# Optimization experiments

Measured on AMD Instinct MI355X. Metric: run time of the kernel, lower is better.

Reference implementation:

```python
import jax, jax.numpy as jnp
from jax import lax

D_MODEL = 1024
BATCH = 16
SEQ = 2048
DEPTH = 1

MEM_LEN = 256
EPS = 1e-6
NEG_INF = -1e30
CONV_WIDTH = 512
CONV_KERNEL = 31
NSA_HEADS = 8
HEAD_DIM = 64
NSA_WIDTH = NSA_HEADS * HEAD_DIM
NSA_KV_GROUPS = 2
HEADS_PER_GROUP = NSA_HEADS // NSA_KV_GROUPS
KV_WIDTH = NSA_KV_GROUPS * HEAD_DIM
MIX_WIDTH = CONV_WIDTH + NSA_WIDTH
ROT_DIM = HEAD_DIM // 4
ROPE_THETA = 500000.0
CMP_BLOCK = 32
CMP_STRIDE = 16
CMP_HIDDEN = 128
SEL_BLOCK = 64
N_SELECT = 16
N_LOCAL_SEL = 2
FORCED_SCORE = 1e9
WINDOW = 512
WIN_Q_BLOCK = 128
SEL_Q_CHUNK = 32
MEM_HEADS = 4
MEM_HEAD_DIM = D_MODEL // MEM_HEADS
PEER_HEADS = 8
PEER_KEYS = 128
PEER_EXPERTS = PEER_KEYS * PEER_KEYS
PEER_QDIM = 256
PEER_HALF = PEER_QDIM // 2
PEER_TOPK = 16
PEER_TOKEN_CHUNK = 128
IN_SIZES = [CONV_WIDTH, CONV_WIDTH, NSA_WIDTH,
            KV_WIDTH, KV_WIDTH, KV_WIDTH, KV_WIDTH, KV_WIDTH, KV_WIDTH,
            3 * NSA_HEADS]
IN_COLS = sum(IN_SIZES)
IN_SPLITS = [sum(IN_SIZES[:i + 1]) for i in range(len(IN_SIZES) - 1)]


def rmsnorm(x, g):
    xf = x.astype(jnp.float32)
    y = xf * lax.rsqrt(jnp.mean(xf * xf, axis=-1, keepdims=True) + EPS)
    return (y * g.astype(jnp.float32)).astype(x.dtype)


def layernorm(x, g, b):
    xf = x.astype(jnp.float32)
    mu = jnp.mean(xf, axis=-1, keepdims=True)
    var = jnp.mean(jnp.square(xf - mu), axis=-1, keepdims=True)
    y = (xf - mu) * lax.rsqrt(var + EPS) * g.astype(jnp.float32) + b.astype(jnp.float32)
    return y.astype(x.dtype)


def masked_softmax(s, mask):
    s = jnp.where(mask, s.astype(jnp.float32), NEG_INF)
    return jax.nn.softmax(s, axis=-1) * mask


def partial_rope(x, positions):
    half = ROT_DIM // 2
    inv = ROPE_THETA ** (-(jnp.arange(half, dtype=jnp.float32) * 2.0 / ROT_DIM))
    ang = positions.astype(jnp.float32)[..., None] * inv
    cos = jnp.cos(ang)[:, :, None, :]
    sin = jnp.sin(ang)[:, :, None, :]
    xr = x[..., :ROT_DIM].astype(jnp.float32)
    x1, x2 = xr[..., :half], xr[..., half:]
    rot = jnp.concatenate([x1 * cos - x2 * sin, x2 * cos + x1 * sin], axis=-1).astype(x.dtype)
    return jnp.concatenate([rot, x[..., ROT_DIM:]], axis=-1)


def conformer_conv(a, b, w_dw, b_dw, ln_g, ln_b):
    u = a * jax.nn.sigmoid(b)
    y = lax.conv_general_dilated(
        u, w_dw[:, None, :], window_strides=(1,), padding=[(CONV_KERNEL - 1, 0)],
        dimension_numbers=('NWC', 'WIO', 'NWC'), feature_group_count=CONV_WIDTH)
    y = layernorm(y + b_dw, ln_g, ln_b)
    return jax.nn.silu(y)


def compress_tokens(kv, pos_emb, w1, b1, w2, b2):
    B, T, G, dh = kv.shape
    n_cmp = (T - CMP_BLOCK) // CMP_STRIDE + 1
    idx = jnp.arange(n_cmp)[:, None] * CMP_STRIDE + jnp.arange(CMP_BLOCK)[None, :]
    blk = kv[:, idx] + pos_emb[:, None, :]
    blk = blk.transpose(0, 1, 3, 2, 4).reshape(B, n_cmp, G, CMP_BLOCK * dh)
    hdn = jax.nn.gelu(blk @ w1 + b1)
    return hdn @ w2 + b2


def nsa_mixer(q, k_c, v_c, k_s, v_s, k_w, v_w, gate_logits, positions,
              cmp_pos, cmp_w1, cmp_b1, cmp_w2, cmp_b2):
    B, T = q.shape[:2]
    G, Hg, dh = NSA_KV_GROUPS, HEADS_PER_GROUP, HEAD_DIM
    scale = dh ** -0.5
    t_idx = jnp.arange(T)
    kvr = lambda t: t.reshape(B, T, G, dh)
    k_c, v_c, k_s, v_s, k_w, v_w = map(kvr, (k_c, v_c, k_s, v_s, k_w, v_w))

    qg = q.reshape(B, T, G, Hg, dh)
    kc = compress_tokens(k_c, cmp_pos[0], cmp_w1[0], cmp_b1[0], cmp_w2[0], cmp_b2[0])
    vc = compress_tokens(v_c, cmp_pos[1], cmp_w1[1], cmp_b1[1], cmp_w2[1], cmp_b2[1])
    n_cmp = kc.shape[1]
    c_start = jnp.arange(n_cmp) * CMP_STRIDE
    s_c = jnp.einsum('btghd,bcgd->bghtc', qg, kc) * scale
    p_c = masked_softmax(s_c, (c_start + CMP_BLOCK - 1)[None, :] <= t_idx[:, None])
    o_cmp = jnp.einsum('bghtc,bcgd->btghd', p_c.astype(vc.dtype), vc)

    n_blk = T // SEL_BLOCK
    s_start = jnp.arange(n_blk) * SEL_BLOCK
    overlap = ((c_start[:, None] <= s_start[None, :] + SEL_BLOCK - 1)
               & (c_start[:, None] + CMP_BLOCK - 1 >= s_start[None, :])).astype(jnp.float32)
    imp = jnp.einsum('bghtc,cs->bgts', p_c, overlap)
    cur = t_idx // SEL_BLOCK
    blk = jnp.arange(n_blk)
    valid = blk[None, :] <= cur[:, None]
    dist = cur[:, None] - blk[None, :]
    forced = (blk[None, :] == 0) | ((dist >= 0) & (dist < N_LOCAL_SEL))
    imp = jnp.where(forced, FORCED_SCORE, jnp.where(valid, imp, -1.0))
    n_sel = min(N_SELECT, n_blk)
    _, sel_idx = lax.top_k(imp, n_sel)

    q_r = partial_rope(q.reshape(B, T, NSA_HEADS, dh), positions).reshape(B, T, G, Hg, dh)
    k_s = partial_rope(k_s, positions)
    k_w = partial_rope(k_w, positions)

    k_blocks = k_s.reshape(B, n_blk, SEL_BLOCK, G, dh).transpose(0, 3, 1, 2, 4)
    v_blocks = v_s.reshape(B, n_blk, SEL_BLOCK, G, dh).transpose(0, 3, 1, 2, 4)
    b_ix = jnp.arange(B)[:, None, None, None]
    g_ix = jnp.arange(G)[None, :, None, None]
    n_keys_sel = n_sel * SEL_BLOCK

    def sel_chunk(ci):
        s0 = ci * SEL_Q_CHUNK
        qc = lax.dynamic_slice_in_dim(q_r, s0, SEL_Q_CHUNK, axis=1)
        ic = lax.dynamic_slice_in_dim(sel_idx, s0, SEL_Q_CHUNK, axis=2)
        kg = k_blocks[b_ix, g_ix, ic].reshape(B, G, SEL_Q_CHUNK, n_keys_sel, dh)
        vg = v_blocks[b_ix, g_ix, ic].reshape(B, G, SEL_Q_CHUNK, n_keys_sel, dh)
        kpos = (ic[..., None] * SEL_BLOCK + jnp.arange(SEL_BLOCK)).reshape(B, G, SEL_Q_CHUNK, n_keys_sel)
        qpos = s0 + jnp.arange(SEL_Q_CHUNK)
        s = jnp.einsum('bqghd,bgqkd->bghqk', qc, kg) * scale
        p = masked_softmax(s, (kpos <= qpos[None, None, :, None])[:, :, None])
        return jnp.einsum('bghqk,bgqkd->bqghd', p.astype(vg.dtype), vg)

    o_slc = lax.map(sel_chunk, jnp.arange(T // SEL_Q_CHUNK))
    o_slc = jnp.moveaxis(o_slc, 0, 1).reshape(B, T, G, Hg, dh)

    k_pad = jnp.pad(k_w, ((0, 0), (WINDOW, 0), (0, 0), (0, 0)))
    v_pad = jnp.pad(v_w, ((0, 0), (WINDOW, 0), (0, 0), (0, 0)))
    band = WINDOW + WIN_Q_BLOCK

    def win_block(bi):
        s0 = bi * WIN_Q_BLOCK
        qb = lax.dynamic_slice_in_dim(q_r, s0, WIN_Q_BLOCK, axis=1)
        kb = lax.dynamic_slice_in_dim(k_pad, s0, band, axis=1)
        vb = lax.dynamic_slice_in_dim(v_pad, s0, band, axis=1)
        kpos = s0 - WINDOW + jnp.arange(band)
        qpos = s0 + jnp.arange(WIN_Q_BLOCK)
        mask = ((kpos[None, :] <= qpos[:, None]) & (kpos[None, :] > qpos[:, None] - WINDOW)
                & (kpos[None, :] >= 0))
        s = jnp.einsum('bqghd,bkgd->bghqk', qb, kb) * scale
        p = masked_softmax(s, mask)
        return jnp.einsum('bghqk,bkgd->bqghd', p.astype(vb.dtype), vb)

    o_win = lax.map(win_block, jnp.arange(T // WIN_Q_BLOCK))
    o_win = jnp.moveaxis(o_win, 0, 1).reshape(B, T, G, Hg, dh)

    g = jax.nn.sigmoid(gate_logits).reshape(B, T, G, Hg, 3)
    out = g[..., 0:1] * o_cmp + g[..., 1:2] * o_slc + g[..., 2:3] * o_win
    return out.reshape(B, T, NSA_WIDTH)


def memory_attention(hn, mem_n, w_q, w_k, w_v, w_o):
    B, T, D = hn.shape
    M = mem_n.shape[1]
    q = (hn @ w_q).reshape(B, T, MEM_HEADS, MEM_HEAD_DIM)
    k = (mem_n @ w_k).reshape(B, M, MEM_HEADS, MEM_HEAD_DIM)
    v = (mem_n @ w_v).reshape(B, M, MEM_HEADS, MEM_HEAD_DIM)
    s = jnp.einsum('bthd,bmhd->bhtm', q, k).astype(jnp.float32) * (MEM_HEAD_DIM ** -0.5)
    p = jax.nn.softmax(s, axis=-1).astype(v.dtype)
    o = jnp.einsum('bhtm,bmhd->bthd', p, v).reshape(B, T, D)
    return o @ w_o


def peer(hn, w_q, sub_keys, u_emb, v_emb):
    B, T, D = hn.shape
    q = (hn @ w_q).reshape(B, T, PEER_HEADS, 2, PEER_HALF)
    s = jnp.einsum('bthpd,hpkd->bthpk', q, sub_keys).astype(jnp.float32)
    s_top, i_top = lax.top_k(s, PEER_TOPK)
    cand = s_top[..., 0, :, None] + s_top[..., 1, None, :]
    cand_idx = i_top[..., 0, :, None] * PEER_KEYS + i_top[..., 1, None, :]
    n_cand = PEER_TOPK * PEER_TOPK
    best, pos = lax.top_k(cand.reshape(B, T, PEER_HEADS, n_cand), PEER_TOPK)
    experts = jnp.take_along_axis(cand_idx.reshape(B, T, PEER_HEADS, n_cand), pos, axis=-1)
    gates = jax.nn.softmax(best, axis=-1).astype(hn.dtype)
    n_tok = B * T
    n_ret = PEER_HEADS * PEER_TOPK
    xs = hn.reshape(n_tok // PEER_TOKEN_CHUNK, PEER_TOKEN_CHUNK, D)
    es = experts.reshape(n_tok // PEER_TOKEN_CHUNK, PEER_TOKEN_CHUNK, n_ret)
    gs = gates.reshape(n_tok // PEER_TOKEN_CHUNK, PEER_TOKEN_CHUNK, n_ret)

    def chunk(args):
        xc, ec, gc = args
        u = u_emb[ec]
        a = jax.nn.gelu(jnp.einsum('nd,nkd->nk', xc, u))
        return jnp.einsum('nk,nkd->nd', gc * a, v_emb[ec])

    y = lax.map(chunk, (xs, es, gs))
    return y.reshape(B, T, D)


def setup_inputs(seed: int = 0) -> dict:
    key = jax.random.key(seed)
    ks = jax.random.split(key, 32)
    L, D = DEPTH, D_MODEL
    nrm = lambda k, shape, sc: jax.random.normal(k, shape, jnp.float32) * sc
    gain = lambda k, shape: 1.0 + 0.02 * jax.random.normal(k, shape, jnp.float32)
    return {
        "x": nrm(ks[0], (BATCH, SEQ, D), 1.0),
        "mem": nrm(ks[1], (BATCH, MEM_LEN, D), 1.0),
        "positions": jnp.broadcast_to(jnp.arange(SEQ, dtype=jnp.int32), (BATCH, SEQ)),
        "mix_norm_g": gain(ks[2], (L, D)),
        "w_in": nrm(ks[3], (L, D, IN_COLS), D ** -0.5),
        "conv_dw_w": nrm(ks[4], (L, CONV_KERNEL, CONV_WIDTH), CONV_KERNEL ** -0.5),
        "conv_dw_b": nrm(ks[5], (L, CONV_WIDTH), 0.02),
        "conv_ln_g": gain(ks[6], (L, CONV_WIDTH)),
        "conv_ln_b": nrm(ks[7], (L, CONV_WIDTH), 0.02),
        "cmp_pos": nrm(ks[8], (L, 2, CMP_BLOCK, HEAD_DIM), 0.02),
        "cmp_w1": nrm(ks[9], (L, 2, CMP_BLOCK * HEAD_DIM, CMP_HIDDEN), (CMP_BLOCK * HEAD_DIM) ** -0.5),
        "cmp_b1": nrm(ks[10], (L, 2, CMP_HIDDEN), 0.02),
# ... rest of the reference not shown
```

## Files before the change

### kernel.hip

```cpp
#include <hip/hip_runtime.h>
#include <hip/hip_bf16.h>
#include <hip/hip_cooperative_groups.h>
#include <cstdio>
#include <cstdint>
namespace cg = cooperative_groups;

#ifndef COOP_MODE
#define COOP_MODE 1
#endif

typedef __attribute__((ext_vector_type(8))) short bf16x8;
typedef __attribute__((ext_vector_type(4))) short bf16x4;
typedef __attribute__((ext_vector_type(4))) float f32x4;
typedef unsigned short u16;

#define DEVI __device__ __forceinline__

constexpr int Bn = 16, T = 2048, D = 1024, NTOK = Bn * T, LDP = 2336;
constexpr int C_Q = 1024, C_KC = 1536, C_VC = 1664, C_KS = 1792, C_VS = 1920, C_KW = 2048, C_VW = 2176, C_GATE = 2304;
constexpr int SMEM_BYTES = 73728;
constexpr int LDA = 1088;
constexpr int LDHF = 1056;
constexpr int LDPQ = 2112;
constexpr int LDW1 = 2112;
constexpr int LDT = 2112;
constexpr int NPHASE = 11;

struct Params {
  const float* x; const float* mem; const int* pos; const float* mix_g; const float* w_in;
  const float* conv_w; const float* conv_b; const float* ln_g; const float* ln_b;
  const float* cmp_pos; const float* cmp_w1; const float* cmp_b1; const float* cmp_w2; const float* cmp_b2;
  const float* w_out; const float* memq_g; const float* memkv_g; const float* w_mq; const float* w_mk;
  const float* w_mv; const float* w_mo; const float* peer_g; const float* peer_wq; const float* peer_sk;
  const float* peer_u; const float* peer_v; const float* final_g;
  float* out;
  u16* hn; u16* proj; u16* mix; float* h; u16* vts; u16* vtw; u16* memn; u16* memk; u16* memvt;
  u16* winT; u16* woutT; u16* wmqT; u16* wmkT; u16* wmvT; u16* wmoT; u16* wpqT; u16* subk; u16* w1T; u16* w2T;
  float* biasp; float* rope; u16* hdn; u16* kc; u16* vcT; float* ssq1; float* ssq2;
  int* experts; float* gates; unsigned char* ub8; unsigned char* vb8; float* uscale; float* vscale; u16* qm; u16* pq;
  unsigned* bar;
};

DEVI int launder(int x) { asm volatile("" : "+v"(x)); return x; }
DEVI u16 f2bf(float f) {
  unsigned u = __float_as_uint(f);
  u += 0x7fffu + ((u >> 16) & 1u);
  return (u16)(u >> 16);
}
DEVI float bf2f(u16 h) { return __uint_as_float(((unsigned)h) << 16); }
DEVI unsigned pack2(float a, float b) { return (unsigned)f2bf(a) | ((unsigned)f2bf(b) << 16); }
DEVI float wave_sum(float v) {
#pragma unroll
  for (int o = 32; o; o >>= 1) v += __shfl_xor(v, o);
  return v;
}
DEVI float sigmoidf_(float x) { return 1.f / (1.f + __expf(-x)); }
DEVI float gelu_tanh(float x) {
  float u = 0.7978845608028654f * (x + 0.044715f * x * x * x);
  return 0.5f * x * (1.f + tanhf(u));
// ... 48 lines not shown
    const float4* p1 = (const float4*)(src + (size_t)(has1 ? r1 : r0) * 1024) + lane * 4;
    float4 v[2][4];
#pragma unroll
    for (int i = 0; i < 4; ++i) { v[0][i] = p0[i]; v[1][i] = p1[i]; }
    float mx[2];
#pragma unroll
    for (int q = 0; q < 2; ++q) {
      float m = 0.f;
#pragma unroll
      for (int i = 0; i < 4; ++i)
        m = fmaxf(m, fmaxf(fmaxf(fabsf(v[q][i].x), fabsf(v[q][i].y)), fmaxf(fabsf(v[q][i].z), fabsf(v[q][i].w))));
      mx[q] = m;
    }
#pragma unroll
    for (int o = 32; o; o >>= 1) { mx[0] = fmaxf(mx[0], __shfl_xor(mx[0], o)); mx[1] = fmaxf(mx[1], __shfl_xor(mx[1], o)); }
#pragma unroll
    for (int q = 0; q < 2; ++q) {
      if (q == 1 && !has1) break;
      const int r = q ? r1 : r0;
      const float sc = mx[q] > 0.f ? 224.f / mx[q] : 1.f;
      if (lane == 0) inv_scale[r] = mx[q] > 0.f ? mx[q] * (1.f / 224.f) : 1.f;
      uint4 o4;
      o4.x = pk4_fp8(v[q][0].x * sc, v[q][0].y * sc, v[q][0].z * sc, v[q][0].w * sc);
      o4.y = pk4_fp8(v[q][1].x * sc, v[q][1].y * sc, v[q][1].z * sc, v[q][1].w * sc);
      o4.z = pk4_fp8(v[q][2].x * sc, v[q][2].y * sc, v[q][2].z * sc, v[q][2].w * sc);
      o4.w = pk4_fp8(v[q][3].x * sc, v[q][3].y * sc, v[q][3].z * sc, v[q][3].w * sc);
      ((uint4*)(dst + (size_t)r * 1024))[lane] = o4;
    }
  }
}

DEVI void rownorm_bf16(const float* __restrict__ src, const float* __restrict__ g, u16* __restrict__ dst,
                       int rows, int gw, int nw, int lane) {
  for (int r = gw; r < rows; r += nw) {
    const float4* pr = (const float4*)(src + (size_t)r * D);
    float4 v[4];
    float ss = 0.f;
#pragma unroll
    for (int i = 0; i < 4; ++i) {
      v[i] = pr[lane + 64 * i];
      ss += v[i].x * v[i].x + v[i].y * v[i].y + v[i].z * v[i].z + v[i].w * v[i].w;
    }
    ss = wave_sum(ss);
    const float rstd = rsqrtf(ss * (1.f / D) + 1e-6f);
#pragma unroll
    for (int i = 0; i < 4; ++i) {
      const float4 gg = ((const float4*)g)[lane + 64 * i];
      uint2 pk;
      pk.x = pack2(v[i].x * rstd * gg.x, v[i].y * rstd * gg.y);
      pk.y = pack2(v[i].z * rstd * gg.z, v[i].w * rstd * gg.w);
      *(uint2*)(dst + (size_t)r * LDA + (size_t)(lane + 64 * i) * 4) = pk;
    }
  }
}

DEVI void phase0(const Params& p) {
  const int tid = launder(threadIdx.x), lane = tid & 63;
  const int gtid = blockIdx.x * 256 + tid, gsz = gridDim.x * 256;
  const int gw = gtid >> 6, nw = gsz >> 6;
  rownorm_bf16(p.x, p.mix_g, p.hn, NTOK, gw, nw, lane);
  rownorm_bf16(p.mem, p.memkv_g, p.memn, Bn * 256, gw, nw, lane);
  tconv(p.w_in, 1024, 2328, p.winT, 2432, LDA, nullptr, gtid, gsz);
  tconv(p.w_out, 1024, 1024, p.woutT, 1024, LDA, nullptr, gtid, gsz);
  tconv(p.w_mq, 1024, 1024, p.wmqT, 1024, LDA, p.memq_g, gtid, gsz);
  tconv(p.w_mk, 1024, 1024, p.wmkT, 1024, LDA, nullptr, gtid, gsz);
  tconv(p.w_mv, 1024, 1024, p.wmvT, 1024, LDA, nullptr, gtid, gsz);
  tconv(p.w_mo, 1024, 1024, p.wmoT, 1024, LDA, nullptr, gtid, gsz);
  tconv(p.peer_wq, 1024, 2048, p.wpqT, 2048, LDA, p.peer_g, gtid, gsz);
  tconv(p.cmp_w1, 2048, 128, p.w1T, 128, LDW1, nullptr, gtid, gsz);
  tconv(p.cmp_w1 + 2048 * 128, 2048, 128, p.w1T + 128 * LDW1, 128, LDW1, nullptr, gtid, gsz);
  tconv(p.cmp_w2, 128, 64, p.w2T, 128, 128, nullptr, gtid, gsz);
  tconv(p.cmp_w2 + 128 * 64, 128, 64, p.w2T + 128 * 128, 128, 128, nullptr, gtid, gsz);
  conv_flat(p.peer_sk, p.subk, (size_t)16 * 128 * 128 / 8, gtid, gsz);
  for (int it = gtid; it < NTOK * 8; it += gsz) {
    const int tok = it >> 3, i = it & 7;
    const float inv = (i == 0) ? 1.000000000e+00f : (i == 1) ? 1.939227432e-01f : (i == 2) ? 3.760603070e-02f : (i == 3) ? 7.292664610e-03f : (i == 4) ? 1.414213562e-03f : (i == 5) ? 2.742481884e-04f : (i == 6) ? 5.318295734e-05f : 1.031338525e-05f;
    const float ang = (float)p.pos[tok] * inv;
    float sv, cv;
    sincosf(ang, &sv, &cv);
    p.rope[tok * 16 + i] = cv;
    p.rope[tok * 16 + 8 + i] = sv;
  }
  for (int o = gw; o < 256; o += nw) {
    const int ty = o >> 7, n = o & 127;
    float s = 0.f;
    for (int k = lane; k < 2048; k += 64)
      s += p.cmp_pos[ty * 2048 + k] * p.cmp_w1[((size_t)ty * 2048 + k) * 128 + n];
    s = wave_sum(s);
    if (lane == 0) p.biasp[o] = s + p.cmp_b1[o];
  }
  for (int it = gtid; it < NTOK; it += gsz) { p.ssq1[it] = 0.f; p.ssq2[it] = 0.f; }
}

template <bool DB, class AF>
DEVI void gemm_mainloop(int tid, u16* sA, u16* sB, AF af, const u16* __restrict__ Bt, int ldb, int m0, int n0, int nk,
                        f32x4 (&acc)[4][4]) {
  const int lane = tid & 63, w = tid >> 6;
  const int wm = w >> 1, wn = w & 1, col = lane & 15, quad = lane >> 4;
#pragma unroll
  for (int i = 0; i < 4; ++i)
#pragma unroll
    for (int j = 0; j < 4; ++j) acc[i][j] = f32x4{0.f, 0.f, 0.f, 0.f};
  uint4 ra0, ra1, ra2, ra3, rb0, rb1, rb2, rb3;
  const int lrow = tid >> 3, lkc = (tid & 7) << 3;
  const u16* bbase = Bt + (size_t)(n0 + lrow) * ldb + lkc;
#define GL_(R, i, kk)                                                     \
  R##a##i = *(const uint4*)af(m0 + lrow + 32 * i, (kk) + lkc);            \
  R##b##i = *(const uint4*)(bbase + (size_t)(32 * i) * ldb + (kk));
#define SS_(R, i, off)                                                    \
  *(uint4*)(sA + (off) + (lrow + 32 * i) * 72 + lkc) = R##a##i;           \
  *(uint4*)(sB + (off) + (lrow + 32 * i) * 72 + lkc) = R##b##i;
#define GL4_(R, kk) GL_(R, 0, kk) GL_(R, 1, kk) GL_(R, 2, kk) GL_(R, 3, kk)
#define SS4_(R, off) SS_(R, 0, off) SS_(R, 1, off) SS_(R, 2, off) SS_(R, 3, off)
#define COMPUTE_(cur)                                                                                                   \
  _Pragma("unroll") for (int ks = 0; ks < 2; ++ks) {                                                                    \
    bf16x8 fa[4], fb[4];                                                                                                \
    _Pragma("unroll") for (int mi = 0; mi < 4; ++mi)                                                                    \
      fa[mi] = *(const bf16x8*)(sA + (cur) + (wm * 64 + 16 * mi + col) * 72 + 32 * ks + 8 * quad);                      \
// ... 258 lines not shown
DEVI void phase3(const Params& p, unsigned char* smem) {
  u16* sA = (u16*)smem; u16* sB = sA + 128 * 72;
#pragma unroll 1
  for (int tile = blockIdx.x; tile < 64; tile += gridDim.x) {
    GEMM_LANE_VARS
    const int ty = tile >> 5, mt = tile & 31;
    const int m0 = mt * 128;
    f32x4 acc[4][4];
    gemm_mainloop<true>(tid, sA, sB, ARow{p.hdn + (size_t)ty * 4096 * 128, 128}, p.w2T + (size_t)ty * 128 * 128, 128, m0, 0, 2, acc);
    if (wn == 0) {
#pragma unroll
      for (int mi = 0; mi < 4; ++mi) {
        const int m = m0 + 16 * mi + wm * 64 + col;
        const int bg = m >> 7, c = m & 127;
#pragma unroll
        for (int ni = 0; ni < 4; ++ni) {
          const int n = 16 * ni + 4 * quad;
          const f32x4 v = acc[ni][mi];
          const float4 bb = *(const float4*)(p.cmp_b2 + ty * 64 + n);
          const float o0 = v[0] + bb.x, o1 = v[1] + bb.y, o2 = v[2] + bb.z, o3 = v[3] + bb.w;
          if (ty == 0) {
            uint2 pk; pk.x = pack2(o0, o1); pk.y = pack2(o2, o3);
            *(uint2*)(p.kc + (size_t)m * 64 + n) = pk;
          } else {
            u16* dst = p.vcT + ((size_t)bg * 64 + n) * 128 + c;
            dst[0] = f2bf(o0); dst[128] = f2bf(o1); dst[256] = f2bf(o2); dst[384] = f2bf(o3);
          }
        }
      }
    }
  }
}

template <int DH, int NQ, int LDK, int LDV, class MaskF>
DEVI void attn_tile(const u16* sK, const u16* sVt, const bf16x8 (&qf)[NQ][DH / 32], f32x4 (&o)[NQ][DH / 16],
                    float (&m)[NQ], float (&l)[NQ], float c2, int lane, MaskF valid) {
  const int col = lane & 15, quad = lane >> 4;
  f32x4 s[NQ][4];
#pragma unroll
  for (int kt = 0; kt < 4; ++kt) {
#pragma unroll
    for (int qt = 0; qt < NQ; ++qt) s[qt][kt] = f32x4{0.f, 0.f, 0.f, 0.f};
#pragma unroll
    for (int ks = 0; ks < DH / 32; ++ks) {
      const bf16x8 kf = *(const bf16x8*)(sK + (16 * kt + col) * LDK + 32 * ks + 8 * quad);
#pragma unroll
      for (int qt = 0; qt < NQ; ++qt) s[qt][kt] = mfma16(kf, qf[qt][ks], s[qt][kt]);
    }
  }
  bf16x8 pb[NQ][2];
#pragma unroll
  for (int qt = 0; qt < NQ; ++qt) {
    float mx = -1e30f;
#pragma unroll
    for (int kt = 0; kt < 4; ++kt)
#pragma unroll
      for (int r = 0; r < 4; ++r) {
        const bool v = valid(qt, 16 * kt + 4 * quad + r);
        const float sv = v ? s[qt][kt][r] : -1e30f;
        s[qt][kt][r] = sv;
        mx = fmaxf(mx, sv);
      }
    mx = fmaxf(mx, __shfl_xor(mx, 16));
    mx = fmaxf(mx, __shfl_xor(mx, 32));
    const float mn = fmaxf(m[qt], mx);
    const float alpha = fexp2((m[qt] - mn) * c2);
    m[qt] = mn;
    float ps = 0.f;
#pragma unroll
    for (int kt = 0; kt < 4; ++kt)
#pragma unroll
      for (int r = 0; r < 4; ++r) {
        const float sv = s[qt][kt][r];
        const float pv = (sv > -1e29f) ? fexp2((sv - mn) * c2) : 0.f;
        ps += pv;
        s[qt][kt][r] = pv;
      }
    l[qt] = l[qt] * alpha + ps;
#pragma unroll
    for (int dt = 0; dt < DH / 16; ++dt) o[qt][dt] *= alpha;
#pragma unroll
    for (int kk = 0; kk < 2; ++kk) {
      union { bf16x8 v; unsigned u[4]; } cv;
      cv.u[0] = pack2(s[qt][2 * kk][0], s[qt][2 * kk][1]);
      cv.u[1] = pack2(s[qt][2 * kk][2], s[qt][2 * kk][3]);
      cv.u[2] = pack2(s[qt][2 * kk + 1][0], s[qt][2 * kk + 1][1]);
      cv.u[3] = pack2(s[qt][2 * kk + 1][2], s[qt][2 * kk + 1][3]);
      pb[qt][kk] = cv.v;
    }
  }
#pragma unroll
  for (int dt = 0; dt < DH / 16; ++dt) {
#pragma unroll
    for (int kk = 0; kk < 2; ++kk) {
      union { bf16x8 v; uint2 h[2]; } cv;
      cv.h[0] = *(const uint2*)(sVt + (16 * dt + col) * LDV + 32 * kk + 4 * quad);
      cv.h[1] = *(const uint2*)(sVt + (16 * dt + col) * LDV + 32 * kk + 16 + 4 * quad);
#pragma unroll
      for (int qt = 0; qt < NQ; ++qt) o[qt][dt] = mfma16(cv.v, pb[qt][kk], o[qt][dt]);
    }
  }
}

DEVI void phase_nsa(const Params& p, unsigned char* smem) {
  u16* sK = (u16*)smem;
  u16* sVt = (u16*)(smem + 18432);
  float* impH = (float*)(smem + 35840);
  float* impT = (float*)(smem + 52736);
  unsigned* selm = (unsigned*)(smem + 56960);
  const float c2 = 0.125f * 1.4426950408889634f;
#pragma unroll 1
  for (int tile = blockIdx.x; tile < 2048; tile += gridDim.x) {
    const int tid = launder(threadIdx.x), lane = tid & 63, w = tid >> 6, col = lane & 15, quad = lane >> 4;
    const int qtile = 63 - (tile >> 5), bg = tile & 31, b = bg >> 1, g = bg & 1, q0 = qtile * 32;
    const int h = g * 4 + w;
    __syncthreads();
    if (tid < 32) selm[tid] = 0u;
    {
      const u16* kcp = p.kc + (size_t)bg * 128 * 64;
      const u16* vcp = p.vcT + (size_t)bg * 64 * 128;
#pragma unroll
      for (int i = 0; i < 4; ++i) {
        const int c = tid + 256 * i;
        const int row = c >> 3, ch = (c & 7) << 3;
        *(uint4*)(sK + row * 72 + ch) = *(const uint4*)(kcp + row * 64 + ch);
        const int row2 = c >> 4, ch2 = (c & 15) << 3;
        *(uint4*)(sVt + row2 * 136 + ch2) = *(const uint4*)(vcp + row2 * 128 + ch2);
      }
    }
    bf16x8 qf[2][2];
    float gate[2][3];
    int tq[2];
#pragma unroll
    for (int qt = 0; qt < 2; ++qt) {
// ... 287 lines not shown
    f32x4 acc[4][4];
    gemm_mainloop<true>(tid, sA, sB, ARow{A, LDA}, Wt, LDA, m0, n0, 16, acc);
#pragma unroll
    for (int mi = 0; mi < 4; ++mi) {
      const int m = m0 + wm * 64 + 16 * mi + col;
      const float rstd = rsqrtf(ssq[m] * (1.f / D) + 1e-6f);
#pragma unroll
      for (int ni = 0; ni < 4; ++ni) {
        const int n = n0 + wn * 64 + 16 * ni + 4 * quad;
        const f32x4 v = acc[ni][mi];
        uint2 pk; pk.x = pack2(v[0] * rstd, v[1] * rstd); pk.y = pack2(v[2] * rstd, v[3] * rstd);
        *(uint2*)(outp + (size_t)m * ldo + n) = pk;
      }
    }
  }
}

DEVI void phase_memattn(const Params& p, unsigned char* smem) {
  u16* sK = (u16*)smem;
  u16* sVt = (u16*)(smem + 33792);
  const float c2 = 0.0625f * 1.4426950408889634f;
#pragma unroll 1
  for (int tile = blockIdx.x; tile < 2048; tile += gridDim.x) {
    const int tid = launder(threadIdx.x), lane = tid & 63, w = tid >> 6, col = lane & 15, quad = lane >> 4;
    const int b = tile >> 7, head = (tile >> 5) & 3, q0 = (tile & 31) * 64;
    const size_t tok = (size_t)b * T + q0 + 16 * w + col;
    bf16x8 qf[1][8];
#pragma unroll
    for (int ks = 0; ks < 8; ++ks) qf[0][ks] = *(const bf16x8*)(p.qm + tok * LDA + head * 256 + 32 * ks + 8 * quad);
    float m[1] = {-1e30f}, l[1] = {0.f};
    f32x4 o[1][16];
#pragma unroll
    for (int dt = 0; dt < 16; ++dt) o[0][dt] = f32x4{0.f, 0.f, 0.f, 0.f};
#pragma unroll 1
    for (int kb = 0; kb < 4; ++kb) {
      __syncthreads();
#pragma unroll
      for (int i = 0; i < 8; ++i) {
        const int c = tid + 256 * i;
        const int row = c >> 5, ch = (c & 31) << 3;
        *(uint4*)(sK + row * 264 + ch) = *(const uint4*)(p.memk + ((size_t)b * 256 + kb * 64 + row) * LDA + head * 256 + ch);
      }
      __builtin_amdgcn_sched_barrier(0);
#pragma unroll
      for (int i = 0; i < 8; ++i) {
        const int c = tid + 256 * i;
        const int row2 = c >> 3, ch2 = (c & 7) << 3;
        *(uint4*)(sVt + row2 * 72 + ch2) = *(const uint4*)(p.memvt + ((size_t)(b * 4 + head) * 256 + row2) * 256 + kb * 64 + ch2);
      }
      __syncthreads();
      attn_tile<256, 1, 264, 72>(sK, sVt, qf, o, m, l, c2, lane, [&](int, int) { return true; });
    }
    float lt = l[0];
    lt += __shfl_xor(lt, 16);
    lt += __shfl_xor(lt, 32);
    const float inv = 1.f / lt;
#pragma unroll
    for (int dt = 0; dt < 16; ++dt) {
      uint2 pk;
      pk.x = pack2(o[0][dt][0] * inv, o[0][dt][1] * inv);
      pk.y = pack2(o[0][dt][2] * inv, o[0][dt][3] * inv);
      *(uint2*)(p.mix + tok * LDA + head * 256 + 16 * dt + 4 * quad) = pk;
    }
  }
}

__constant__ unsigned char kCandI[64] = {0,0,0,0,0,0,0,0,0,0,0,0,0,0,0,0, 1,1,1,1,1,1,1,1, 2,2,2,2,2, 3,3,3,3, 4,4,4, 5,5, 6,6, 7,7,
                                          8, 9, 10, 11, 12, 13, 14, 15, 0,0,0,0,0,0,0,0,0,0,0,0,0,0};
__constant__ unsigned char kCandJ[64] = {0,1,2,3,4,5,6,7,8,9,10,11,12,13,14,15, 0,1,2,3,4,5,6,7, 0,1,2,3,4, 0,1,2,3, 0,1,2, 0,1, 0,1, 0,1,
                                          0, 0, 0, 0, 0, 0, 0, 0, 0,0,0,0,0,0,0,0,0,0,0,0,0,0};

DEVI unsigned score_key(float v, int idx) {
  unsigned u = __float_as_uint(v);
  u = (u & 0x80000000u) ? ~u : (u | 0x80000000u);
  return (u & ~127u) | (unsigned)(127 - idx);
}
DEVI float key_score(unsigned k) {
  k &= ~127u;
  const unsigned u = (k & 0x80000000u) ? (k & 0x7fffffffu) : ~k;
  return __uint_as_float(u);
}

DEVI void phase_peer_route(const Params& p, unsigned char* smem) {
  u16* sA = (u16*)smem; u16* sB = sA + 128 * 72;
  unsigned* sScore = (unsigned*)smem;
// ... 97 lines not shown
        unsigned u = __float_as_uint(v[r]);
        u = (u & 0x80000000u) ? ~u : (u | 0x80000000u);
        ku[r] = act ? (((u >> 16) << 6) | (unsigned)(63 - lane)) : 0u;
        thr[r] = 0u;
      }
#pragma unroll
      for (int bit = 21; bit >= 0; --bit) {
#pragma unroll
        for (int r = 0; r < 4; ++r) {
          const unsigned cand = thr[r] | (1u << bit);
          const int cnt = __popcll(__ballot(ku[r] >= cand));
          thr[r] = (cnt >= 16) ? cand : thr[r];
        }
      }
#pragma unroll
      for (int r = 0; r < 4; ++r) {
        const bool sel = act && (ku[r] >= thr[r]);
        const unsigned long long ms = __ballot(sel);
        const int slot = __builtin_amdgcn_mbcnt_hi((unsigned)(ms >> 32), __builtin_amdgcn_mbcnt_lo((unsigned)ms, 0u));
        const float vmax = __int_as_float(__builtin_amdgcn_readlane(__float_as_int(v[r]), 0));
        const float e = sel ? __expf(v[r] - vmax) : 0.f;
        const float tot = wave_sum(e);
        if (sel) {
          const int eid = (127 - (int)(k0[r] & 127u)) * 128 + (127 - (int)(k1[r] & 127u));
          const size_t o = (size_t)(m0 + tb + r) * 128 + hd * 16 + slot;
          p.experts[o] = eid;
          p.gates[o] = e / tot;
        }
      }
    }
  }
}

DEVI void phase_peer_gather(const Params& p) {
  const int w0_ = threadIdx.x >> 6;
#pragma unroll 1
  for (int tok = blockIdx.x * 4 + w0_; tok < NTOK; tok += gridDim.x * 4) {
    const int tid = launder(threadIdx.x), lane = tid & 63;
    const uint4* hp4 = (const uint4*)(p.hn + (size_t)tok * LDA + lane * 16);
    float hv[16], xn[16], y[16];
    {
      const uint4 a0 = hp4[0], a1 = hp4[1];
      const unsigned hu[8] = {a0.x, a0.y, a0.z, a0.w, a1.x, a1.y, a1.z, a1.w};
#pragma unroll
      for (int i = 0; i < 8; ++i) { hv[2 * i] = __uint_as_float(hu[i] << 16); hv[2 * i + 1] = __uint_as_float(hu[i] & 0xffff0000u); }
    }
    float ss = 0.f;
#pragma unroll
    for (int i = 0; i < 16; ++i) ss += hv[i] * hv[i];
    ss = wave_sum(ss);
    const float rstd = rsqrtf(ss * (1.f / D) + 1e-6f);
    {
      const float4* g4 = (const float4*)p.peer_g + lane * 4;
      const float4 a0 = g4[0], a1 = g4[1], a2 = g4[2], a3 = g4[3];
      const float gg[16] = {a0.x, a0.y, a0.z, a0.w, a1.x, a1.y, a1.z, a1.w, a2.x, a2.y, a2.z, a2.w, a3.x, a3.y, a3.z, a3.w};
#pragma unroll
      for (int i = 0; i < 16; ++i) { xn[i] = hv[i] * rstd * gg[i]; y[i] = 0.f; }
    }
    const int e0 = p.experts[(size_t)tok * 128 + lane], e1 = p.experts[(size_t)tok * 128 + 64 + lane];
    const float g0 = p.gates[(size_t)tok * 128 + lane], g1 = p.gates[(size_t)tok * 128 + 64 + lane];
    const float su0 = p.uscale[e0], su1 = p.uscale[e1];
    const float sv0 = p.vscale[e0], sv1 = p.vscale[e1];
    float cf0 = 0.f, cf1 = 0.f, dsum = 0.f;
    uint4 ca[8], cb[8];
#define LOADB_(R, bi)                                                                                   \
    _Pragma("unroll") for (int u = 0; u < 8; ++u) {                                                       \
// ... 25 lines not shown
        const float snd = b4 ? v4[i] : v4[2 + i], kp = b4 ? v4[2 + i] : v4[i];                           \
        v2[i] = kp + __shfl_xor(snd, 16);                                                                \
      }                                                                                                  \
      float v1;                                                                                          \
      { const float snd = b3 ? v2[0] : v2[1], kp = b3 ? v2[1] : v2[0]; v1 = kp + __shfl_xor(snd, 8); }   \
      v1 += __shfl_xor(v1, 4);                                                                           \
      v1 += __shfl_xor(v1, 2);                                                                           \
      v1 += __shfl_xor(v1, 1);                                                                           \
                \
      const float got = __shfl(v1, fsrc);                                                                \
      if ((lane >> 3) == ((bi) & 7)) dsum = got;                                                         \
    }                                                                                                    \
    if (((bi) & 7) == 7) {                                                                               \
      if (((bi) >> 3) & 1) cf1 = gelu_tanh(dsum * su1) * g1 * sv1; else cf0 = gelu_tanh(dsum * su0) * g0 * sv0; \
    }
#define COMPV_(R, bi)                                                                                   \
    _Pragma("unroll") for (int u = 0; u < 8; ++u) {                                                       \
      const int kk_ = (((bi) & 7) << 3) + u;                                                             \
      const float ck_ = __int_as_float(__builtin_amdgcn_readlane(__float_as_int((((bi) >> 3) & 1) ? cf1 : cf0), kk_)); \
      const f32x2 ck2 = {ck_, ck_};                                                                      \
      const unsigned uu[4] = {R[u].x, R[u].y, R[u].z, R[u].w};                                           \
      _Pragma("unroll") for (int j = 0; j < 4; ++j) {                                                     \
        const f32x2 lo = __builtin_amdgcn_cvt_pk_f32_fp8((int)uu[j], false);                             \
        const f32x2 hi = __builtin_amdgcn_cvt_pk_f32_fp8((int)uu[j], true);                              \
        y2[2 * j] = ck2 * lo + y2[2 * j];                                                                \
        y2[2 * j + 1] = ck2 * hi + y2[2 * j + 1];                                                        \
      }                                                                                                  \
    }
    const bool b5 = (lane & 32) != 0, b4 = (lane & 16) != 0, b3 = (lane & 8) != 0;
    const int fsrc = ((lane & 4) << 3) | ((lane & 2) << 3) | ((lane & 1) << 3);
    f32x2 xn2[8], y2[8];
#pragma unroll
    for (int i = 0; i < 8; ++i) { xn2[i] = f32x2{xn[2 * i], xn[2 * i + 1]}; y2[i] = f32x2{0.f, 0.f}; }
    LOADB_(ca, 0)
#pragma unroll 1
    for (int bi = 0; bi < 16; bi += 2) {
      LOADB_(cb, bi + 1)
      COMPU_(ca, bi)
      LOADB_(ca, bi + 2)
      COMPU_(cb, bi + 1)
    }
#pragma unroll 1
    for (int bi = 16; bi < 32; bi += 2) {
      LOADB_(cb, bi + 1)
      COMPV_(ca, bi)
      if (bi + 2 < 32) { LOADB_(ca, bi + 2) }
      COMPV_(cb, bi + 1)
    }
#undef LOADB_
#undef COMPU_
#undef COMPV_
#pragma unroll
    for (int i = 0; i < 8; ++i) { y[2 * i] = y2[i][0]; y[2 * i + 1] = y2[i][1]; }
    float s2 = 0.f;
    {
      const uint4 a0 = hp4[0], a1 = hp4[1];
      const unsigned hu[8] = {a0.x, a0.y, a0.z, a0.w, a1.x, a1.y, a1.z, a1.w};
#pragma unroll
      for (int i = 0; i < 8; ++i) {
        y[2 * i] += __uint_as_float(hu[i] << 16);
        y[2 * i + 1] += __uint_as_float(hu[i] & 0xffff0000u);
        s2 += y[2 * i] * y[2 * i] + y[2 * i + 1] * y[2 * i + 1];
      }
    }
    s2 = wave_sum(s2);
    const float rs2 = rsqrtf(s2 * (1.f / D) + 1e-6f);
    {
      const float4* g4 = (const float4*)p.final_g + lane * 4;
      const float4 a0 = g4[0], a1 = g4[1], a2 = g4[2], a3 = g4[3];
      float4* o4 = (float4*)(p.out + (size_t)tok * D) + lane * 4;
      o4[0] = make_float4(y[0] * rs2 * a0.x, y[1] * rs2 * a0.y, y[2] * rs2 * a0.z, y[3] * rs2 * a0.w);
      o4[1] = make_float4(y[4] * rs2 * a1.x, y[5] * rs2 * a1.y, y[6] * rs2 * a1.z, y[7] * rs2 * a1.w);
      o4[2] = make_float4(y[8] * rs2 * a2.x, y[9] * rs2 * a2.y, y[10] * rs2 * a2.z, y[11] * rs2 * a2.w);
      o4[3] = make_float4(y[12] * rs2 * a3.x, y[13] * rs2 * a3.y, y[14] * rs2 * a3.z, y[15] * rs2 * a3.w);
// ... 46 lines not shown
    const unsigned gen = old / nloc;
    if (old + 1u == (gen + 1u) * nloc) {
      __builtin_amdgcn_fence(__ATOMIC_RELEASE, "agent");
      asm volatile("s_waitcnt vmcnt(0)" ::: "memory");
      const unsigned og = xb_add(&bar[XB_TOP], 1u);
      const unsigned tg = og / nx;
      if (og + 1u == (tg + 1u) * nx) xb_add(&bar[XB_TOPGEN], 1u);
      else XB_SPIN(xb_ld(&bar[XB_TOPGEN]) == tg, bar);
      __builtin_amdgcn_fence(__ATOMIC_ACQUIRE, "agent");
      xb_add(&bar[XB_XGEN(b.x)], 1u);
      asm volatile("s_waitcnt vmcnt(0)" ::: "memory");
    } else {
      XB_SPIN(xb_ld(&bar[XB_XGEN(b.x)]) == gen, bar);
      __builtin_amdgcn_fence(__ATOMIC_ACQUIRE, "agent");
      asm volatile("s_waitcnt vmcnt(0)" ::: "memory");
    }
  }
  __syncthreads();
}

template <bool COOP>
__global__ void __launch_bounds__(256, 2) mega(Params p, int ph_lo, int ph_hi) {
  __shared__ __attribute__((aligned(16))) unsigned char smem[SMEM_BYTES];
  __shared__ uint4 xb_words;
  if (threadIdx.x == 0) xb_words = make_uint4(0u, 0u, 0u, 0u);
  __syncthreads();
  XcdBarrier xb = xcd_barrier_post(p.bar, (volatile LAS unsigned*)&xb_words);
  (void)xb;
  if (COOP && ph_hi > 1000) cg::this_grid().sync();
#ifdef REPEAT_MASK
#define RUN_PHASE(i, call)                                                                   \
  if (ph_lo <= (i) && (i) <= ph_hi) {                                                        \
    call;                                                                                    \
    if (COOP && ((REPEAT_MASK >> (i)) & 1)) { cg::this_grid().sync(); call; }                \
    if (COOP && (i) < ph_hi) cg::this_grid().sync();                                         \
  }
#else
#define RUN_PHASE(i, call)                                                                   \
  if (ph_lo <= (i) && (i) <= ph_hi) {                                                        \
    call;                                                                                    \
    if (COOP && (i) < ph_hi) {                                                               \
      xcd_barrier(xb);                                                                       \
    }                                                                                        \
  }
#endif
  RUN_PHASE(0, phase0(p))
  RUN_PHASE(1, phase1(p, smem))
  RUN_PHASE(2, phase2(p, smem))
  RUN_PHASE(3, phase3(p, smem))
  RUN_PHASE(4, phase_nsa(p, smem))
  RUN_PHASE(5, phase_resid<false>(p, smem, p.mix, p.woutT, p.x, p.ssq1))
  RUN_PHASE(6, phase_scaled(p, smem, p.hn, p.wmqT, 8, p.ssq1, p.qm, LDA))
  RUN_PHASE(7, phase_memattn(p, smem))
  RUN_PHASE(8, phase_resid<true>(p, smem, p.mix, p.wmoT, nullptr, p.ssq2))
  RUN_PHASE(9, phase_scaled(p, smem, p.hn, p.wpqT, 16, p.ssq2, p.pq, LDPQ))
  RUN_PHASE(10, phase_peer_route(p, smem))
  RUN_PHASE(11, phase_peer_gather(p))
#undef RUN_PHASE
}

extern "C" void kernel_launch(void* const* d_in, const int* in_sizes, int n_in, void* d_out, int out_size, void* d_ws,
                              size_t ws_size, hipStream_t stream) {
  (void)in_sizes; (void)n_in; (void)out_size; (void)ws_size;
  Params p{};
  p.x = (const float*)d_in[0]; p.mem = (const float*)d_in[1]; p.pos = (const int*)d_in[2];
  p.mix_g = (const float*)d_in[3]; p.w_in = (const float*)d_in[4]; p.conv_w = (const float*)d_in[5];
  p.conv_b = (const float*)d_in[6]; p.ln_g = (const float*)d_in[7]; p.ln_b = (const float*)d_in[8];
  p.cmp_pos = (const float*)d_in[9]; p.cmp_w1 = (const float*)d_in[10]; p.cmp_b1 = (const float*)d_in[11];
  p.cmp_w2 = (const float*)d_in[12]; p.cmp_b2 = (const float*)d_in[13]; p.w_out = (const float*)d_in[14];
  p.memq_g = (const float*)d_in[15]; p.memkv_g = (const float*)d_in[16]; p.w_mq = (const float*)d_in[17];
  p.w_mk = (const float*)d_in[18]; p.w_mv = (const float*)d_in[19]; p.w_mo = (const float*)d_in[20];
  p.peer_g = (const float*)d_in[21]; p.peer_wq = (const float*)d_in[22]; p.peer_sk = (const float*)d_in[23];
  p.peer_u = (const float*)d_in[24]; p.peer_v = (const float*)d_in[25]; p.final_g = (const float*)d_in[26];
  p.out = (float*)d_out;
  unsigned char* ws = (unsigned char*)d_ws;
  size_t off = 0;
  auto take = [&](size_t bytes) { unsigned char* r = ws + off; off += (bytes + 255) & ~(size_t)255; return r; };
  unsigned char* regA = take((size_t)NTOK * LDA * 2);
  unsigned char* regB = take((size_t)NTOK * LDP * 2);
  unsigned char* regC = take((size_t)NTOK * LDA * 2);
  p.hn = (u16*)regA;
  p.proj = (u16*)regB; p.qm = (u16*)regB; p.pq = (u16*)regB;
  p.mix = (u16*)regC; p.experts = (int*)regC; p.gates = (float*)(regC + (size_t)NTOK * 128 * 4);
  {
    unsigned char* tb = regC + (size_t)2 * NTOK * 128 * 4;
    p.ub8 = tb; p.vb8 = tb + (size_t)16384 * 1024;
    p.uscale = (float*)(tb + (size_t)2 * 16384 * 1024); p.vscale = p.uscale + 16384;
  }
  p.h = nullptr;
  p.vts = (u16*)take((size_t)Bn * 2 * 64 * LDT * 2);
// ... 45 lines not shown
```

Measured before the change: 3.060 ms.

## Pipeline memory-attention tile loads, split PEER gather into two phases, pair-row rmsnorm

Memory attention now prefetches the next K/V tiles into registers while the current QK and PV MFMA steps run. To allow this, attn_tile is split into attn_qk and attn_pv so shared-memory stores can sit between them. The PEER gather is split into two grid phases: the first half of expert blocks writes partial gate/accumulator state to global memory, and the second phase resumes from it. This adds an extra grid barrier and extra global traffic. The rownorm now processes two rows per wave for more memory-level parallelism, the bias-projection loop is unrolled, and the debug repeat macro uses the XCD barrier.

```diff
diff --git a/kernel.hip b/kernel.hip
--- a/kernel.hip
+++ b/kernel.hip
@@ -24,7 +24,7 @@
 constexpr int LDPQ = 2112;
 constexpr int LDW1 = 2112;
 constexpr int LDT = 2112;
-constexpr int NPHASE = 11;
+constexpr int NPHASE = 12;
 
 struct Params {
   const float* x; const float* mem; const int* pos; const float* mix_g; const float* w_in;
@@ -139,24 +139,35 @@
 
 DEVI void rownorm_bf16(const float* __restrict__ src, const float* __restrict__ g, u16* __restrict__ dst,
                        int rows, int gw, int nw, int lane) {
-  for (int r = gw; r < rows; r += nw) {
-    const float4* pr = (const float4*)(src + (size_t)r * D);
-    float4 v[4];
-    float ss = 0.f;
+  for (int r0 = gw; r0 < rows; r0 += 2 * nw) {
+    const int r1 = r0 + nw;
+    const bool has1 = r1 < rows;
+    const float4* pa = (const float4*)(src + (size_t)r0 * D);
+    const float4* pb = (const float4*)(src + (size_t)(has1 ? r1 : r0) * D);
+    float4 va[4], vb[4];
+    float sa = 0.f, sb = 0.f;
+#pragma unroll
+    for (int i = 0; i < 4; ++i) { va[i] = pa[lane + 64 * i]; vb[i] = pb[lane + 64 * i]; }
 #pragma unroll
     for (int i = 0; i < 4; ++i) {
-      v[i] = pr[lane + 64 * i];
-      ss += v[i].x * v[i].x + v[i].y * v[i].y + v[i].z * v[i].z + v[i].w * v[i].w;
-    }
-    ss = wave_sum(ss);
-    const float rstd = rsqrtf(ss * (1.f / D) + 1e-6f);
+      sa += va[i].x * va[i].x + va[i].y * va[i].y + va[i].z * va[i].z + va[i].w * va[i].w;
+      sb += vb[i].x * vb[i].x + vb[i].y * vb[i].y + vb[i].z * vb[i].z + vb[i].w * vb[i].w;
+    }
+#pragma unroll
+    for (int o = 32; o; o >>= 1) { sa += __shfl_xor(sa, o); sb += __shfl_xor(sb, o); }
+    const float ra = rsqrtf(sa * (1.f / D) + 1e-6f), rb = rsqrtf(sb * (1.f / D) + 1e-6f);
 #pragma unroll
     for (int i = 0; i < 4; ++i) {
       const float4 gg = ((const float4*)g)[lane + 64 * i];
       uint2 pk;
-      pk.x = pack2(v[i].x * rstd * gg.x, v[i].y * rstd * gg.y);
-      pk.y = pack2(v[i].z * rstd * gg.z, v[i].w * rstd * gg.w);
-      *(uint2*)(dst + (size_t)r * LDA + (size_t)(lane + 64 * i) * 4) = pk;
+      pk.x = pack2(va[i].x * ra * gg.x, va[i].y * ra * gg.y);
+      pk.y = pack2(va[i].z * ra * gg.z, va[i].w * ra * gg.w);
+      *(uint2*)(dst + (size_t)r0 * LDA + (size_t)(lane + 64 * i) * 4) = pk;
+      if (has1) {
+        pk.x = pack2(vb[i].x * rb * gg.x, vb[i].y * rb * gg.y);
+        pk.y = pack2(vb[i].z * rb * gg.z, vb[i].w * rb * gg.w);
+        *(uint2*)(dst + (size_t)r1 * LDA + (size_t)(lane + 64 * i) * 4) = pk;
+      }
     }
   }
 }
@@ -191,6 +202,7 @@
   for (int o = gw; o < 256; o += nw) {
     const int ty = o >> 7, n = o & 127;
     float s = 0.f;
+#pragma unroll 8
     for (int k = lane; k < 2048; k += 64)
       s += p.cmp_pos[ty * 2048 + k] * p.cmp_w1[((size_t)ty * 2048 + k) * 128 + n];
     s = wave_sum(s);
@@ -515,9 +527,9 @@
   }
 }
 
-template <int DH, int NQ, int LDK, int LDV, class MaskF>
-DEVI void attn_tile(const u16* sK, const u16* sVt, const bf16x8 (&qf)[NQ][DH / 32], f32x4 (&o)[NQ][DH / 16],
-                    float (&m)[NQ], float (&l)[NQ], float c2, int lane, MaskF valid) {
+template <int DH, int NQ, int LDK, class MaskF>
+DEVI void attn_qk(const u16* sK, const bf16x8 (&qf)[NQ][DH / 32], f32x4 (&o)[NQ][DH / 16], float (&m)[NQ], float (&l)[NQ],
+                  float c2, int lane, MaskF valid, bf16x8 (&pb)[NQ][2]) {
   const int col = lane & 15, quad = lane >> 4;
   f32x4 s[NQ][4];
 #pragma unroll
@@ -531,7 +543,6 @@
       for (int qt = 0; qt < NQ; ++qt) s[qt][kt] = mfma16(kf, qf[qt][ks], s[qt][kt]);
     }
   }
-  bf16x8 pb[NQ][2];
 #pragma unroll
   for (int qt = 0; qt < NQ; ++qt) {
     float mx = -1e30f;
@@ -572,6 +583,10 @@
       pb[qt][kk] = cv.v;
     }
   }
+}
+template <int DH, int NQ, int LDV>
+DEVI void attn_pv(const u16* sVt, const bf16x8 (&pb)[NQ][2], f32x4 (&o)[NQ][DH / 16], int lane) {
+  const int col = lane & 15, quad = lane >> 4;
 #pragma unroll
   for (int dt = 0; dt < DH / 16; ++dt) {
 #pragma unroll
@@ -583,6 +598,13 @@
       for (int qt = 0; qt < NQ; ++qt) o[qt][dt] = mfma16(cv.v, pb[qt][kk], o[qt][dt]);
     }
   }
+}
+template <int DH, int NQ, int LDK, int LDV, class MaskF>
+DEVI void attn_tile(const u16* sK, const u16* sVt, const bf16x8 (&qf)[NQ][DH / 32], f32x4 (&o)[NQ][DH / 16],
+                    float (&m)[NQ], float (&l)[NQ], float c2, int lane, MaskF valid) {
+  bf16x8 pb[NQ][2];
+  attn_qk<DH, NQ, LDK>(sK, qf, o, m, l, c2, lane, valid, pb);
+  attn_pv<DH, NQ, LDV>(sVt, pb, o, lane);
 }
 
 DEVI void phase_nsa(const Params& p, unsigned char* smem) {
@@ -936,25 +958,44 @@
     f32x4 o[1][16];
 #pragma unroll
     for (int dt = 0; dt < 16; ++dt) o[0][dt] = f32x4{0.f, 0.f, 0.f, 0.f};
+    uint4 rg0, rg1, rg2, rg3, rg4, rg5, rg6, rg7;
+    const int krow = tid >> 5, kch = (tid & 31) << 3;
+    const int vrow = tid >> 3, vch = (tid & 7) << 3;
+#define LK1_(i, kbx) rg##i = *(const uint4*)(p.memk + ((size_t)b * 256 + (kbx) * 64 + krow + 8 * i) * LDA + head * 256 + kch);
+#define SK1_(i) *(uint4*)(sK + (krow + 8 * i) * 264 + kch) = rg##i;
+#define LV1_(i, kbx) rg##i = *(const uint4*)(p.memvt + ((size_t)(b * 4 + head) * 256 + vrow + 32 * i) * 256 + (kbx) * 64 + vch);
+#define SV1_(i) *(uint4*)(sVt + (vrow + 32 * i) * 72 + vch) = rg##i;
+#define LOADK_(kbx) LK1_(0, kbx) LK1_(1, kbx) LK1_(2, kbx) LK1_(3, kbx) LK1_(4, kbx) LK1_(5, kbx) LK1_(6, kbx) LK1_(7, kbx)
+#define STOREK_() SK1_(0) SK1_(1) SK1_(2) SK1_(3) SK1_(4) SK1_(5) SK1_(6) SK1_(7)
+#define LOADV_(kbx) LV1_(0, kbx) LV1_(1, kbx) LV1_(2, kbx) LV1_(3, kbx) LV1_(4, kbx) LV1_(5, kbx) LV1_(6, kbx) LV1_(7, kbx)
+#define STOREV_() SV1_(0) SV1_(1) SV1_(2) SV1_(3) SV1_(4) SV1_(5) SV1_(6) SV1_(7)
+    __syncthreads();
+    LOADK_(0)
+    STOREK_()
+    LOADV_(0)
+    __syncthreads();
 #pragma unroll 1
     for (int kb = 0; kb < 4; ++kb) {
+      bf16x8 pb[1][2];
+      attn_qk<256, 1, 264>(sK, qf, o, m, l, c2, lane, [&](int, int) { return true; }, pb);
+      STOREV_()
+      if (kb < 3) { LOADK_(kb + 1) }
       __syncthreads();
-#pragma unroll
-      for (int i = 0; i < 8; ++i) {
-        const int c = tid + 256 * i;
-        const int row = c >> 5, ch = (c & 31) << 3;
-        *(uint4*)(sK + row * 264 + ch) = *(const uint4*)(p.memk + ((size_t)b * 256 + kb * 64 + row) * LDA + head * 256 + ch);
-      }
-      __builtin_amdgcn_sched_barrier(0);
-#pragma unroll
-      for (int i = 0; i < 8; ++i) {
-        const int c = tid + 256 * i;
-        const int row2 = c >> 3, ch2 = (c & 7) << 3;
-        *(uint4*)(sVt + row2 * 72 + ch2) = *(const uint4*)(p.memvt + ((size_t)(b * 4 + head) * 256 + row2) * 256 + kb * 64 + ch2);
+      attn_pv<256, 1, 72>(sVt, pb, o, lane);
+      if (kb < 3) {
+        STOREK_()
+        LOADV_(kb + 1)
       }
       __syncthreads();
-      attn_tile<256, 1, 264, 72>(sK, sVt, qf, o, m, l, c2, lane, [&](int, int) { return true; });
-    }
+    }
+#undef LOADK_
+#undef STOREK_
+#undef LOADV_
+#undef STOREV_
+#undef LK1_
+#undef SK1_
+#undef LV1_
+#undef SV1_
     float lt = l[0];
     lt += __shfl_xor(lt, 16);
     lt += __shfl_xor(lt, 32);
@@ -1118,6 +1159,7 @@
   }
 }
 
+template <int PART>
 DEVI void phase_peer_gather(const Params& p) {
   const int w0_ = threadIdx.x >> 6;
 #pragma unroll 1
@@ -1209,14 +1251,21 @@
     f32x2 xn2[8], y2[8];
 #pragma unroll
     for (int i = 0; i < 8; ++i) { xn2[i] = f32x2{xn[2 * i], xn[2 * i + 1]}; y2[i] = f32x2{0.f, 0.f}; }
-    LOADB_(ca, 0)
-#pragma unroll 1
-    for (int bi = 0; bi < 16; bi += 2) {
-      LOADB_(cb, bi + 1)
-      COMPU_(ca, bi)
-      LOADB_(ca, bi + 2)
-      COMPU_(cb, bi + 1)
-    }
+    if (PART == 0) {
+      LOADB_(ca, 0)
+#pragma unroll 1
+      for (int bi = 0; bi < 16; bi += 2) {
+        LOADB_(cb, bi + 1)
+        COMPU_(ca, bi)
+        if (bi + 2 < 16) { LOADB_(ca, bi + 2) }
+        COMPU_(cb, bi + 1)
+      }
+      p.gates[(size_t)tok * 128 + lane] = cf0;
+      p.gates[(size_t)tok * 128 + 64 + lane] = cf1;
+      continue;
+    }
+    cf0 = g0; cf1 = g1;
+    LOADB_(ca, 16)
 #pragma unroll 1
     for (int bi = 16; bi < 32; bi += 2) {
       LOADB_(cb, bi + 1)
@@ -1329,8 +1378,8 @@
 #define RUN_PHASE(i, call)                                                                   \
   if (ph_lo <= (i) && (i) <= ph_hi) {                                                        \
     call;                                                                                    \
-    if (COOP && ((REPEAT_MASK >> (i)) & 1)) { cg::this_grid().sync(); call; }                \
-    if (COOP && (i) < ph_hi) cg::this_grid().sync();                                         \
+    if (COOP && ((REPEAT_MASK >> (i)) & 1)) { xcd_barrier(xb); call; }                       \
+    if (COOP && (i) < ph_hi) xcd_barrier(xb);                                                \
   }
 #else
 #define RUN_PHASE(i, call)                                                                   \
@@ -1352,7 +1401,8 @@
   RUN_PHASE(8, phase_resid<true>(p, smem, p.mix, p.wmoT, nullptr, p.ssq2))
   RUN_PHASE(9, phase_scaled(p, smem, p.hn, p.wpqT, 16, p.ssq2, p.pq, LDPQ))
   RUN_PHASE(10, phase_peer_route(p, smem))
-  RUN_PHASE(11, phase_peer_gather(p))
+  RUN_PHASE(11, phase_peer_gather<0>(p))
+  RUN_PHASE(12, phase_peer_gather<1>(p))
 #undef RUN_PHASE
 }
 
```

Result: faster. 2.934 ms (-4.1%).
